# Kernel tuning notes

Measured on AMD Instinct MI355X. Metric: run time of the kernel, lower is better.

The kernel has to match this reference:

```python
import jax, jax.numpy as jnp
from jax import lax
import numpy as np

D_MODEL = 1024
BATCH = 8
SEQ = 2048
DEPTH = 1
DEC_BATCH = 128
DEC_SEQ = 4

N_META = 16
EPS = 1e-6
H_A = 8
DK_A = 128
DV_A = 128
D_QK_A = H_A * DK_A
D_A = H_A * DV_A
CONV_W = 4
GDN_CHUNK = 64
GDN_QKV = 2 * D_QK_A + D_A
H_B = 16
N_B = 64
D_B = H_B * N_B
LORA_W = 64
LORA_A = 64
GN_EPS = N_B * 1e-5
RWKV_SHIFT = 3 * D_B + LORA_W + LORA_A + D_B
OFF_GDN_QKV = 0
OFF_GDN_A = OFF_GDN_QKV + GDN_QKV
OFF_GDN_B = OFF_GDN_A + H_A
OFF_GDN_Z = OFF_GDN_B + H_A
OFF_RWKV = OFF_GDN_Z + D_A
OFF_GATE = OFF_RWKV + RWKV_SHIFT
D_IN = OFF_GATE + 2 * D_MODEL


def rmsnorm(x, w):
    xf = x.astype(jnp.float32)
    xf = xf * lax.rsqrt(jnp.mean(xf * xf, axis=-1, keepdims=True) + EPS)
    return (xf * w.astype(jnp.float32)).astype(x.dtype)


def l2norm(x):
    return x * lax.rsqrt(jnp.sum(x * x, axis=-1, keepdims=True) + 1e-6)


def gdn_chunked(q, k, v, g, beta, s0, chunk):
    B, T, H, DK = q.shape
    DV = v.shape[-1]
    n = T // chunk

    def to_chunks(t):
        return jnp.moveaxis(t.reshape((B, n, chunk) + t.shape[2:]), 3, 2)

    q, k, v, g, beta = (to_chunks(t) for t in (q, k, v, g, beta))
    gc = jnp.cumsum(g, axis=-1)
    tril = jnp.tril(jnp.ones((chunk, chunk), dtype=bool))
    strict = jnp.tril(jnp.ones((chunk, chunk), dtype=bool), k=-1)
    diff = gc[..., :, None] - gc[..., None, :]
    decay = jnp.where(tril, jnp.exp(jnp.where(tril, diff, 0.0)), 0.0)
    k_beta = k * beta[..., None]
    v_beta = v * beta[..., None]
    lower = jnp.where(strict, jnp.einsum('bnhik,bnhjk->bnhij', k_beta, k) * decay, 0.0)
    eye = jnp.eye(chunk, dtype=q.dtype)
    t_inv = lax.linalg.triangular_solve(eye + lower, jnp.broadcast_to(eye, lower.shape),
                                        left_side=True, lower=True)
    u = jnp.einsum('bnhij,bnhjv->bnhiv', t_inv, v_beta)
    w = jnp.einsum('bnhij,bnhjk->bnhik', t_inv, k_beta * jnp.exp(gc)[..., None])
    qk = jnp.where(tril, jnp.einsum('bnhik,bnhjk->bnhij', q, k) * decay, 0.0)
    g_last = gc[..., -1]
    k_tail = k * jnp.exp(g_last[..., None] - gc)[..., None]

    def step(s, inp):
        q_c, gc_c, u_c, w_c, qk_c, gl_c, kt_c = inp
        v_new = u_c - jnp.einsum('bhck,bhkv->bhcv', w_c, s)
        o = (jnp.einsum('bhck,bhkv->bhcv', q_c * jnp.exp(gc_c)[..., None], s)
             + jnp.einsum('bhij,bhjv->bhiv', qk_c, v_new))
        s = s * jnp.exp(gl_c)[..., None, None] + jnp.einsum('bhck,bhcv->bhkv', kt_c, v_new)
        return s, o

    xs = tuple(jnp.moveaxis(t, 1, 0) for t in (q, gc, u, w, qk, g_last, k_tail))
    s, o = lax.scan(step, s0, xs)
    o = jnp.transpose(o, (1, 0, 3, 2, 4)).reshape(B, T, H, DV)
    return o, s


def rwkv7_scan(r, w_log, k, v, kk, a, s0):
    def step(s, inp):
        r_t, w_t, k_t, v_t, kk_t, a_t = inp
        sa = jnp.einsum('bhvk,bhk->bhv', s, kk_t)
        s = (s * jnp.exp(w_t)[:, :, None, :] - sa[..., None] * (kk_t * a_t)[:, :, None, :]
             + v_t[..., None] * k_t[:, :, None, :])
        y = jnp.einsum('bhvk,bhk->bhv', s, r_t)
        return s, y

    xs = tuple(jnp.moveaxis(t, 1, 0) for t in (r, w_log, k, v, kk, a))
    s, ys = lax.scan(step, s0, xs)
    return jnp.moveaxis(ys, 0, 1), s


def hybrid_layer(x, x_prev, conv_buf, s_gdn, s_rwkv, front_pad, chunk,
                 ln1_w, w_in, gdn_conv_w, gdn_a_log, gdn_dt_bias, gdn_norm_w, w_out_a,
                 rwkv_mu, rwkv_w0, rwkv_w2, rwkv_a0, rwkv_a2, rwkv_k_k, rwkv_k_a, rwkv_r_k,
                 rwkv_gn_w, rwkv_gn_b, w_out_b, w_out):
    f32 = jnp.float32
    B, T, _ = x.shape
    h = rmsnorm(x, ln1_w)
    p = jnp.einsum('btd,de->bte', h, w_in)

    qkv_raw = p[..., OFF_GDN_QKV:OFF_GDN_A]
    conv_in = jnp.concatenate([conv_buf.astype(p.dtype), qkv_raw], axis=1)
    qkv = conv_in[:, 0:T] * gdn_conv_w[0]
    for i in range(1, CONV_W):
        qkv = qkv + conv_in[:, i:i + T] * gdn_conv_w[i]
    qkv = jax.nn.silu(qkv.astype(f32))
    q = l2norm(qkv[..., :D_QK_A].reshape(B, T, H_A, DK_A)) * (DK_A ** -0.5)
    k = l2norm(qkv[..., D_QK_A:2 * D_QK_A].reshape(B, T, H_A, DK_A))
    v = qkv[..., 2 * D_QK_A:].reshape(B, T, H_A, DV_A)
    g = -jnp.exp(gdn_a_log.astype(f32)) * jax.nn.softplus(
        p[..., OFF_GDN_A:OFF_GDN_B].astype(f32) + gdn_dt_bias.astype(f32))
    beta = jax.nn.sigmoid(p[..., OFF_GDN_B:OFF_GDN_Z].astype(f32))
    pad4 = ((0, 0), (front_pad, 0), (0, 0), (0, 0))
    pad3 = ((0, 0), (front_pad, 0), (0, 0))
    o_a, s_gdn_new = gdn_chunked(jnp.pad(q, pad4), jnp.pad(k, pad4), jnp.pad(v, pad4),
                                 jnp.pad(g, pad3), jnp.pad(beta, pad3), s_gdn.astype(f32), chunk)
    o_a = o_a[:, front_pad:]
    z_a = p[..., OFF_GDN_Z:OFF_RWKV].astype(f32).reshape(B, T, H_A, DV_A)
    o_a = rmsnorm(o_a, gdn_norm_w) * jax.nn.silu(z_a)
    branch_a = jnp.einsum('bte,ed->btd', o_a.reshape(B, T, D_A).astype(x.dtype), w_out_a)

    w_b = w_in[:, OFF_RWKV:OFF_GATE]
    pb = p[..., OFF_RWKV:OFF_GATE]
    pb_first = jnp.einsum('bd,de->be', x_prev.astype(h.dtype), w_b)
    pb_prev = jnp.concatenate([pb_first[:, None].astype(pb.dtype), pb[:, :-1]], axis=1)
    mix = (pb + rwkv_mu * (pb_prev - pb)).astype(f32)
    r = mix[..., 0:D_B]
    kb = mix[..., D_B:2 * D_B]
    vb = mix[..., 2 * D_B:3 * D_B]
    wd = mix[..., 3 * D_B:3 * D_B + LORA_W]
    ad = mix[..., 3 * D_B + LORA_W:3 * D_B + LORA_W + LORA_A]
    z_b = mix[..., 3 * D_B + LORA_W + LORA_A:]
    w_raw = rwkv_w0.astype(f32) + jnp.tanh(wd) @ rwkv_w2.astype(f32)
    w_log = -jnp.exp(-jax.nn.softplus(-w_raw) - 0.5)
    a = jax.nn.sigmoid(rwkv_a0.astype(f32) + ad @ rwkv_a2.astype(f32))
    kk = l2norm((kb * rwkv_k_k.astype(f32)).reshape(B, T, H_B, N_B))
    kb = kb * (1.0 + (a - 1.0) * rwkv_k_a.astype(f32))
    r4 = r.reshape(B, T, H_B, N_B)
    k4 = kb.reshape(B, T, H_B, N_B)
    v4 = vb.reshape(B, T, H_B, N_B)
    y, s_rwkv_new = rwkv7_scan(r4, w_log.reshape(B, T, H_B, N_B), k4, v4, kk,
                               a.reshape(B, T, H_B, N_B), s_rwkv.astype(f32))
    mu = jnp.mean(y, axis=-1, keepdims=True)
    var = jnp.mean(jnp.square(y - mu), axis=-1, keepdims=True)
    yn = (y - mu) * lax.rsqrt(var + GN_EPS)
    yn = yn.reshape(B, T, D_B) * rwkv_gn_w.astype(f32) + rwkv_gn_b.astype(f32)
    bonus = jnp.sum(r4 * k4 * rwkv_r_k.astype(f32), axis=-1, keepdims=True) * v4
    o_b = (yn + bonus.reshape(B, T, D_B)) * jax.nn.silu(z_b)
    branch_b = jnp.einsum('bte,ed->btd', o_b.astype(x.dtype), w_out_b)

    gates = jax.nn.sigmoid(p[..., OFF_GATE:].astype(f32))
    merged = gates[..., :D_MODEL] * branch_a.astype(f32) + gates[..., D_MODEL:] * branch_b.astype(f32)
    x_new = x + jnp.einsum('btd,de->bte', merged.astype(x.dtype), w_out)
    new_state = (s_gdn_new.astype(x.dtype), conv_in[:, T:].astype(x.dtype),
                 s_rwkv_new.astype(x.dtype), h[:, -1])
    return x_new, new_state


def setup_inputs(seed: int = 0) -> dict:
    key = jax.random.key(seed)
    ks = jax.random.split(key, 32)
    f32 = jnp.float32
    nrm = lambda i, shape, s: (jax.random.normal(ks[i], shape, f32) * s)
    dt = jnp.exp(jax.random.uniform(ks[10], (DEPTH, H_A), f32, np.log(1e-3), np.log(1e-1)))
    return {
        "x_prompt": nrm(0, (BATCH, SEQ, D_MODEL), 1.0),
        "x_sample": nrm(1, (DEC_BATCH, DEC_SEQ, D_MODEL), 1.0),
        "state_gdn": nrm(2, (DEPTH, DEC_BATCH, H_A, DK_A, DV_A), 0.1),
        "state_gdn_conv": nrm(3, (DEPTH, DEC_BATCH, CONV_W - 1, GDN_QKV), 1.0),
        "state_rwkv": nrm(4, (DEPTH, DEC_BATCH, H_B, N_B, N_B), 0.1),
        "state_shift": nrm(5, (DEPTH, DEC_BATCH, D_MODEL), 1.0),
        "meta_tokens": nrm(6, (N_META, D_MODEL), 1.0),
        "ln1_w": 1.0 + nrm(7, (DEPTH, D_MODEL), 0.02),
        "w_in": nrm(8, (DEPTH, D_MODEL, D_IN), D_MODEL ** -0.5),
        "gdn_conv_w": nrm(9, (DEPTH, CONV_W, GDN_QKV), CONV_W ** -0.5),
        "gdn_a_log": jnp.log(jax.random.uniform(ks[11], (DEPTH, H_A), f32, 1.0, 16.0)),
        "gdn_dt_bias": dt + jnp.log(-jnp.expm1(-dt)),
        "gdn_norm_w": 1.0 + nrm(12, (DEPTH, DV_A), 0.02),
        "w_out_a": nrm(13, (DEPTH, D_A, D_MODEL), D_A ** -0.5),
        "rwkv_mu": jax.random.uniform(ks[14], (DEPTH, RWKV_SHIFT), f32, 0.0, 1.0),
        "rwkv_w0": jax.random.uniform(ks[15], (DEPTH, D_B), f32, -5.0, 0.5),
        "rwkv_w2": nrm(16, (DEPTH, LORA_W, D_B), 0.1),
        "rwkv_a0": nrm(17, (DEPTH, D_B), 0.1),
        "rwkv_a2": nrm(18, (DEPTH, LORA_A, D_B), 0.1),
        "rwkv_k_k": 0.85 + nrm(19, (DEPTH, D_B), 0.02),
        "rwkv_k_a": 1.0 + nrm(20, (DEPTH, D_B), 0.02),
        "rwkv_r_k": nrm(21, (DEPTH, H_B, N_B), 0.1),
        "rwkv_gn_w": 1.0 + nrm(22, (DEPTH, D_B), 0.02),
        "rwkv_gn_b": nrm(23, (DEPTH, D_B), 0.01),
        "w_out_b": nrm(24, (DEPTH, D_B, D_MODEL), D_B ** -0.5),
        "w_out": nrm(25, (DEPTH, D_MODEL, D_MODEL), D_MODEL ** -0.5),
        "lnf_w": 1.0 + nrm(26, (D_MODEL,), 0.02),
    }


def reference(x_prompt, x_sample, state_gdn, state_gdn_conv, state_rwkv, state_shift,
              meta_tokens, ln1_w, w_in, gdn_conv_w, gdn_a_log, gdn_dt_bias, gdn_norm_w, w_out_a,
              rwkv_mu, rwkv_w0, rwkv_w2, rwkv_a0, rwkv_a2, rwkv_k_k, rwkv_k_a, rwkv_r_k,
              rwkv_gn_w, rwkv_gn_b, w_out_b, w_out, lnf_w):
    dt = x_prompt.dtype
    bp = x_prompt.shape[0]
    xp = jnp.concatenate([jnp.broadcast_to(meta_tokens.astype(dt)[None], (bp, N_META, D_MODEL)),
                          x_prompt], axis=1)
    xs = x_sample
    front_pad = (-N_META) % GDN_CHUNK
    prompt_states = []
    sample_states = []
    for l in range(DEPTH):
        lw = (ln1_w[l], w_in[l], gdn_conv_w[l], gdn_a_log[l], gdn_dt_bias[l], gdn_norm_w[l], w_out_a[l],
              rwkv_mu[l], rwkv_w0[l], rwkv_w2[l], rwkv_a0[l], rwkv_a2[l], rwkv_k_k[l], rwkv_k_a[l],
              rwkv_r_k[l], rwkv_gn_w[l], rwkv_gn_b[l], w_out_b[l], w_out[l])
        xp, st_p = hybrid_layer(xp, jnp.zeros((bp, D_MODEL), dt),
                                jnp.zeros((bp, CONV_W - 1, GDN_QKV), dt),
                                jnp.zeros((bp, H_A, DK_A, DV_A), dt),
                                jnp.zeros((bp, H_B, N_B, N_B), dt),
                                front_pad, GDN_CHUNK, *lw)
        xs, st_s = hybrid_layer(xs, state_shift[l], state_gdn_conv[l], state_gdn[l], state_rwkv[l],
                                0, xs.shape[1], *lw)
# ... rest of the reference not shown
```

## Files before the change

### kernel.hip

```cpp
#include <hip/hip_runtime.h>
#include <hip/hip_cooperative_groups.h>
#include <cstdio>
namespace cg = cooperative_groups;

#define LAS __attribute__((address_space(3)))
typedef unsigned short bf16_t;
typedef short bf16x8 __attribute__((ext_vector_type(8)));
typedef float f32x4 __attribute__((ext_vector_type(4)));
typedef unsigned u32x4 __attribute__((ext_vector_type(4)));
typedef unsigned u32x2 __attribute__((ext_vector_type(2)));

constexpr int D = 1024;
constexpr int NBATCH = 8, SEQ = 2048, NMETA = 16, DECB = 128, DECT = 4;
constexpr int XROWS = NBATCH * SEQ;
constexpr int EX_SAMP = 16, EX_SHIFT = 528, EX_END = 656;
constexpr int HROWS = 17152, HTILES = 67;
constexpr int NSEG = 8, SEGTOK = SEQ / NSEG;
constexpr int CPS = SEGTOK / 64;
constexpr int TPB = SEGTOK / 256;
constexpr int LT_PROMPT = NBATCH * TPB;
constexpr int LEX0 = LT_PROMPT * 256;
constexpr int LROWS = LEX0 + 768;
constexpr int NP = 10496, NPB = 8448, NT_IN = 41, NT_PB = 33;
constexpr int C_A = 3072, C_B = 3080, C_Z = 3088, C_RW = 4112, C_GATE_REF = 8336;
constexpr int RW_SHIFT = 4224;

constexpr size_t O_YP = 0, O_YS = 16777216, O_GDN_P = 17301504, O_CONV_P = 18350080, O_RWKV_P = 18423808, O_SHIFT_P = 18948096,
                 O_GDN_S = 18956288, O_CONV_S = 35733504, O_RWKV_S = 36913152, O_SHIFT_S = 45301760;

constexpr size_t al256(size_t x) { return (x + 255) & ~(size_t)255; }
constexpr size_t WS_WT_IN = 0;
constexpr size_t WS_WT_A = al256(WS_WT_IN + (size_t)NP * D * 2);
constexpr size_t WS_WT_B = al256(WS_WT_A + (size_t)D * D * 2);
constexpr size_t WS_WT_O = al256(WS_WT_B + (size_t)D * D * 2);
constexpr size_t WS_H = al256(WS_WT_O + (size_t)D * D * 2);
constexpr size_t WS_OB = al256(WS_H + (size_t)HROWS * D * 2);
constexpr size_t WS_P = al256(WS_OB + (size_t)HROWS * D * 2);
constexpr size_t WS_ORAW = al256(WS_P + (size_t)LROWS * NPB * 2);
constexpr size_t WS_YRAW = al256(WS_ORAW + (size_t)LROWS * D * 4);
constexpr size_t WS_C0 = al256(WS_YRAW + (size_t)LROWS * D * 4);
constexpr size_t WS_C1 = al256(WS_C0 + (size_t)LROWS * D * 2);
constexpr size_t WS_GEX = al256(WS_C1 + (size_t)LROWS * D * 2);
constexpr size_t WS_CHALO = al256(WS_GEX + (size_t)768 * 2048 * 2);
constexpr size_t WS_PHALO = al256(WS_CHALO + (size_t)2 * NBATCH * 3 * NPB * 2);
constexpr size_t WS_PK = al256(WS_PHALO + (size_t)2 * NBATCH * NPB * 2);
constexpr int PK_CONVW = 0, PK_ALOG = 12288, PK_DTB = 12296, PK_NORMW = 12304, PK_MU = 12432, PK_W0 = 16656, PK_W2 = 17680, PK_A0 = 83216, PK_A2 = 84240,
              PK_KK = 149776, PK_KA = 150800, PK_RK = 151824, PK_GNW = 152848, PK_GNB = 153872, PK_LNF = 154896, PK_END = 155920;
constexpr size_t WS_BAR = al256(WS_PK + (size_t)PK_END * 4);
constexpr size_t WS_W2T = al256(WS_BAR + 16384);
constexpr size_t WS_A2T = al256(WS_W2T + 131072);
constexpr size_t WS_GP = al256(WS_A2T + 131072);
constexpr int GP_AP = 0, GP_QH = 32768, GP_KH = 49152, GP_OH = 81920, GP_EGL = 98304, GP_G = 98560, GP_STRIDE = 114944;
constexpr int RP_AP = 0, RP_RH = 8192, RP_KH = 16384, RP_YH = 24576, RP_C1 = 32768, RP_C0 = 40960, RP_PC = 49152, RP_STRIDE = 49408;
constexpr size_t WS_RP = al256(WS_GP + (size_t)(CPS + 1) * 64 * GP_STRIDE);
constexpr size_t WS_END = al256(WS_RP + (size_t)(CPS + 1) * 128 * RP_STRIDE);
constexpr size_t WS_MG = WS_GP;
static_assert((size_t)HROWS * D * 2 <= WS_END - WS_GP, "MERGED must fit in the prep records");
static_assert((size_t)HROWS * D * 4 <= (size_t)LROWS * NPB * 2 + 2 * (size_t)LROWS * D * 4, "TMP must fit in P+ORAW+YRAW");
static_assert(WS_END <= (size_t)268435456, "workspace");

constexpr int LDS_TOTAL = 163840;
struct Params { const float* in[27]; float* out; unsigned char* ws; };

__device__ __forceinline__ float bf2f(bf16_t v) { return __uint_as_float(((unsigned)v) << 16); }
typedef __bf16 bf16n2 __attribute__((ext_vector_type(2)));
typedef float f32n2 __attribute__((ext_vector_type(2)));
__device__ __forceinline__ unsigned cvt_pk_bf16(float lo, float hi) { const f32n2 v = {lo, hi}; return __builtin_bit_cast(unsigned, __builtin_convertvector(v, bf16n2)); }
__device__ __forceinline__ unsigned pk2(float lo, float hi) { return cvt_pk_bf16(lo, hi); }
__device__ __forceinline__ unsigned f2bf(float f) { return cvt_pk_bf16(f, 0.f) & 0xffffu; }
__device__ __forceinline__ float sigm(float x) { return __builtin_amdgcn_rcpf(1.f + __expf(-x)); }
__device__ __forceinline__ float silu_(float x) { return x * __builtin_amdgcn_rcpf(1.f + __expf(-x)); }
__device__ __forceinline__ float softplus_(float x) { return fmaxf(x, 0.f) + log1pf(expf(-fabsf(x))); }
__device__ __forceinline__ float wave_sum(float v) {
#pragma unroll
    for (int o = 1; o < 64; o <<= 1) v += __shfl_xor(v, o);
    return v;
}
__device__ __forceinline__ void unpack8(const u32x4 rw, float (&x)[8]) {
    x[0] = __uint_as_float(rw.x << 16); x[1] = __uint_as_float(rw.x & 0xffff0000u); x[2] = __uint_as_float(rw.y << 16); x[3] = __uint_as_float(rw.y & 0xffff0000u);
    x[4] = __uint_as_float(rw.z << 16); x[5] = __uint_as_float(rw.z & 0xffff0000u); x[6] = __uint_as_float(rw.w << 16); x[7] = __uint_as_float(rw.w & 0xffff0000u); }
__device__ __forceinline__ u32x4 pack8(const float (&x)[8]) { return (u32x4){pk2(x[0], x[1]), pk2(x[2], x[3]), pk2(x[4], x[5]), pk2(x[6], x[7])}; }

__device__ __forceinline__ int otid() { int t = threadIdx.x; asm volatile("" : "+v"(t)); return t; }
__device__ __forceinline__ int obid() { int t = blockIdx.x; asm volatile("" : "+s"(t)); return t; }
__device__ __forceinline__ float tanh_(float x) { const float e = __expf(2.f * x); return 1.f - 2.f * __builtin_amdgcn_rcpf(e + 1.f); }
template <int CTRL> __device__ __forceinline__ float dppf(float x) { return __builtin_bit_cast(float, __builtin_amdgcn_mov_dpp(__builtin_bit_cast(int, x), CTRL, 0xf, 0xf, true)); }
__device__ __forceinline__ float rowsum16(float x) { x += dppf<0x128>(x); x += dppf<0x124>(x); x += dppf<0x122>(x); x += dppf<0x121>(x); return x; }


#define XB_TMO      128
#define XB_XCNT(j)  (256  + 64 * (j))
#define XB_XSUB(j)  (1280 + 64 * (j))
#define XB_XGEN(j)  (2304 + 64 * (j))
#define XB_TOP      3328
#define XB_TOPGEN   3392
#define XCD_BAR_WORDS 3456
#define XB_SPIN_CAP (1u << 22)
__device__ __forceinline__ unsigned xb_ld(unsigned* p)              { return __hip_atomic_load(p, __ATOMIC_RELAXED, __HIP_MEMORY_SCOPE_AGENT); }
__device__ __forceinline__ unsigned xb_add(unsigned* p, unsigned v) { return __hip_atomic_fetch_add(p, v, __ATOMIC_RELAXED, __HIP_MEMORY_SCOPE_AGENT); }
__device__ __forceinline__ unsigned xb_xcc_id() { return (unsigned)__builtin_amdgcn_s_getreg((3 << 11) | 20) & 0xFu; }
#define XB_SPIN(cond, bar) do { unsigned _sp = 0; while (cond) { __builtin_amdgcn_s_sleep(1); \
    if ((++_sp & 255u) == 0u) { if (xb_ld(&(bar)[XB_TMO])) break; if (_sp > XB_SPIN_CAP) { atomicAdd(&(bar)[XB_TMO], 1u); break; } } } } while (0)
// ... 80 lines not shown
#define PG8_STAGE(bufoff, gbase, voff) do { _Pragma("unroll") for (int _i = 0; _i < 2; ++_i) \
        __builtin_amdgcn_global_load_lds((const unsigned*)((const char*)(gbase) + (voff)[_i]), (LAS unsigned*)(lds + (bufoff) + ldsw + _i * 8192), 16, 0, 0); } while (0)
#define PG8_LDA(dst, b, h) do { _Pragma("unroll") for (int m = 0; m < 4; ++m) _Pragma("unroll") for (int k = 0; k < 2; ++k) dst[m][k] = *(const LAS bf16x8*)(lds + PG8_SA(b, h) + aoff + m * 2048 + k * 1024); } while (0)
#define PG8_LDB(dst, b, h) do { _Pragma("unroll") for (int n = 0; n < 2; ++n) _Pragma("unroll") for (int k = 0; k < 2; ++k) dst[n][k] = *(const LAS bf16x8*)(lds + PG8_SB(b, h) + boff + n * 2048 + k * 1024); } while (0)
#define PG8_MMA(ai, bj, At, Bt) do { __builtin_amdgcn_s_setprio(1); _Pragma("unroll") for (int m = 0; m < 4; ++m) _Pragma("unroll") for (int n = 0; n < 2; ++n) _Pragma("unroll") for (int k = 0; k < 2; ++k) \
        acc[ai][bj][m][n] = __builtin_amdgcn_mfma_f32_16x16x32_bf16(Bt[n][k], At[m][k], acc[ai][bj][m][n], 0, 0, 0); __builtin_amdgcn_s_setprio(0); } while (0)
#define PG8_WAIT_V(n) asm volatile("s_waitcnt vmcnt(" #n ")" ::: "memory")
#define PG8_WAIT_L(n) asm volatile("s_waitcnt lgkmcnt(" #n ")" ::: "memory")
#define PG8_BAR __builtin_amdgcn_s_barrier()
#define PG8_SCHED __builtin_amdgcn_sched_barrier(0)
    Unit cur, nxt; int ui = 0;
    if (!S.next(0, cur)) return;
    f32x4 acc[2][2][4][2];
#pragma unroll
    for (int a = 0; a < 2; ++a)
#pragma unroll
        for (int b = 0; b < 2; ++b)
#pragma unroll
            for (int m = 0; m < 4; ++m)
#pragma unroll
                for (int n = 0; n < 2; ++n) acc[a][b][m][n] = (f32x4){0.f, 0.f, 0.f, 0.f};
    bf16x8 At[4][2], B0[2][2], B1[2][2];
    const char* cA = S.a_ptr(cur); const char* cB = S.b_ptr(cur);
    PG8_STAGE(PG8_SB(0, 0), cB, voffB); PG8_STAGE(PG8_SA(0, 0), cA, voffA); PG8_STAGE(PG8_SB(0, 1), cB + hstep, voffB); PG8_STAGE(PG8_SA(0, 1), cA + hstep, voffA);
    if (wr == 1) PG8_BAR;
    PG8_WAIT_V(4); PG8_BAR;
    PG8_STAGE(PG8_SB(1, 0), cB + kstep, voffB); PG8_STAGE(PG8_SA(1, 0), cA + kstep, voffA); PG8_STAGE(PG8_SB(1, 1), cB + hstep + kstep, voffB);
    PG8_WAIT_V(6); PG8_BAR;
    for (;;) {
        const bool has_next = S.next(ui + 1, nxt);
        const char* nA = has_next ? S.a_ptr(nxt) : cA; const char* nB = has_next ? S.b_ptr(nxt) : cB;
        for (int t = 0; t < nt; t += 2) {
            const bool last = (t == nt - 2);
            const char* a1 = cA + (size_t)(t + 1) * kstep;
            const char* a2 = last ? nA : cA + (size_t)(t + 2) * kstep; const char* b2 = last ? nB : cB + (size_t)(t + 2) * kstep;
            const char* a3 = a2 + kstep; const char* b3 = b2 + kstep;
            PG8_LDB(B0, 0, 0); PG8_SCHED; PG8_LDA(At, 0, 0); PG8_STAGE(PG8_SA(1, 1), a1 + hstep, voffA);
            PG8_WAIT_L(8); PG8_BAR; PG8_WAIT_L(0); PG8_MMA(0, 0, At, B0); PG8_BAR; PG8_SCHED;
            PG8_LDB(B1, 0, 1); PG8_STAGE(PG8_SB(0, 0), b2, voffB);
            PG8_BAR; PG8_WAIT_L(0); PG8_MMA(0, 1, At, B1); PG8_BAR;
            PG8_LDA(At, 0, 1); PG8_STAGE(PG8_SA(0, 0), a2, voffA);
            PG8_BAR; PG8_WAIT_L(0); PG8_MMA(1, 0, At, B0); PG8_BAR; PG8_SCHED;
            PG8_STAGE(PG8_SB(0, 1), b2 + hstep, voffB);
            PG8_WAIT_V(6); PG8_BAR; PG8_MMA(1, 1, At, B1); PG8_BAR;
            PG8_LDB(B0, 1, 0); PG8_SCHED; PG8_LDA(At, 1, 0); PG8_STAGE(PG8_SA(0, 1), a2 + hstep, voffA);
            PG8_WAIT_L(8); PG8_BAR; PG8_WAIT_L(0); PG8_MMA(0, 0, At, B0); PG8_BAR; PG8_SCHED;
            PG8_LDB(B1, 1, 1); PG8_STAGE(PG8_SB(1, 0), b3, voffB);
            PG8_BAR; PG8_WAIT_L(0); PG8_MMA(0, 1, At, B1); PG8_BAR;
            PG8_LDA(At, 1, 1); PG8_STAGE(PG8_SA(1, 0), a3, voffA);
            PG8_BAR; PG8_WAIT_L(0); PG8_MMA(1, 0, At, B0); PG8_BAR; PG8_SCHED;
            PG8_STAGE(PG8_SB(1, 1), b3 + hstep, voffB);
            PG8_WAIT_V(6); PG8_BAR; PG8_MMA(1, 1, At, B1); PG8_BAR;
        }
        E(acc, cur, wr, wc, fr, fq);
        if (!has_next) break;
        if (!E.keep(cur)) {
#pragma unroll
        for (int a = 0; a < 2; ++a)
#pragma unroll
            for (int b = 0; b < 2; ++b)
#pragma unroll
                for (int m = 0; m < 4; ++m)
#pragma unroll
                    for (int n = 0; n < 2; ++n) acc[a][b][m][n] = (f32x4){0.f, 0.f, 0.f, 0.f};
        }
        cur = nxt; cA = nA; cB = nB; ++ui;
    }
    PG8_WAIT_V(0);
    if (wr == 0) PG8_BAR;
    PG8_BAR;
#undef PG8_SA
#undef PG8_SB
#undef PG8_STAGE
#undef PG8_LDA
#undef PG8_LDB
#undef PG8_MMA
#undef PG8_WAIT_V
#undef PG8_WAIT_L
#undef PG8_BAR
#undef PG8_SCHED
}
}
using pg8::Unit;

struct SchedIn {
    pg8::OrderBase ob; int seg; const char* A; const char* B;
    __device__ bool next(int i, Unit& u) const { return ob.nextb(i, u); }
    __device__ const char* a_ptr(const Unit& u) const {
        const int gt = u.pm < LT_PROMPT ? ((u.pm / TPB) * (SEQ / 256) + seg * TPB + (u.pm % TPB)) : (XROWS / 256 + (u.pm - LT_PROMPT));
        return A + (size_t)gt * 256 * D * 2; }
    __device__ const char* b_ptr(const Unit& u) const { return B + (size_t)u.pn * 256 * D * 2; }
};
struct SchedAB {
    pg8::OrderBase ob; int pm0, wfix; const char* A0; const char* A1; const char* B0; const char* B1;
    __device__ bool next(int i, Unit& u) const { const bool ok = wfix < 0 ? ob.nextb(i >> 1, u) : ob.nextb(i, u); u.pm += pm0; u.w = wfix < 0 ? (i & 1) : wfix; return ok; }
    __device__ const char* a_ptr(const Unit& u) const { return (u.w ? A1 : A0) + (size_t)u.pm * 256 * D * 2; }
    __device__ const char* b_ptr(const Unit& u) const { return (u.w ? B1 : B0) + (size_t)u.pn * 256 * D * 2; }
};
struct SchedO {
    pg8::OrderBase ob; int pm0; const char* A; const char* B;
    __device__ bool next(int i, Unit& u) const { const bool ok = ob.nextb(i, u); u.pm += pm0; return ok; }
    __device__ const char* a_ptr(const Unit& u) const { return A + (size_t)u.pm * 256 * D * 2; }
    __device__ const char* b_ptr(const Unit& u) const { return B + (size_t)u.pn * 256 * D * 2; }
};

struct EpiIn {
    static constexpr bool PERM = true;
    bf16_t* P; bf16_t* gex; float* out; int seg;
    __device__ __forceinline__ bool keep(const Unit&) const { return false; }
    __device__ __forceinline__ void operator()(const f32x4 (&acc)[2][2][4][2], const Unit& u, int wr, int wc, int fr, int fq) const {
        const int lr0 = u.pm * 256 + wr * 64 + fr;
        const int c0 = u.pn * 256 + wc * 32 + 8 * fq;
#pragma unroll
        for (int ai = 0; ai < 2; ++ai)
#pragma unroll
            for (int m = 0; m < 4; ++m) {
                const int lr = lr0 + ai * 128 + m * 16;
                bf16_t* rowp;
                if (u.pn < NT_PB) rowp = P + (size_t)lr * NPB + c0;
                else if (lr < LEX0) { const int b = lr / SEGTOK; const size_t grow = (size_t)b * SEQ + seg * SEGTOK + (lr % SEGTOK); rowp = (bf16_t*)(out + O_YP + grow * D) + (c0 - NPB); }
                else rowp = gex + (size_t)(lr - LEX0) * 2048 + (c0 - NPB);
#pragma unroll
                for (int bj = 0; bj < 2; ++bj) { const f32x4 v0 = acc[ai][bj][m][0], v1 = acc[ai][bj][m][1];
                    u32x4 w; w.x = cvt_pk_bf16(v0[0], v0[1]); w.y = cvt_pk_bf16(v0[2], v0[3]); w.z = cvt_pk_bf16(v1[0], v1[1]); w.w = cvt_pk_bf16(v1[2], v1[3]);
                    *(u32x4*)(rowp + bj * 128) = w; }
            }
    }
};
struct EpiAB {
    static constexpr bool PERM = true;
    bf16_t* tmp; bf16_t* merged; const bf16_t* gex; const float* out; int pairmode;
    __device__ __forceinline__ bool keep(const Unit& u) const { return pairmode && u.w == 0; }
    __device__ __forceinline__ void operator()(f32x4 (&acc)[2][2][4][2], const Unit& u, int wr, int wc, int fr, int fq) const {
        const int row0 = u.pm * 256 + wr * 64 + fr, col0 = u.pn * 256 + wc * 32 + 8 * fq;
        if (pairmode) {
#pragma unroll
            for (int ai = 0; ai < 2; ++ai) {
                const bf16_t* g0[4];
#pragma unroll
                for (int m = 0; m < 4; ++m) { const int grow = row0 + ai * 128 + m * 16;
                    g0[m] = (grow < XROWS) ? (const bf16_t*)(out + O_YP + (size_t)grow * D) : (gex + (size_t)(grow - XROWS) * 2048); }
#pragma unroll
                for (int mp = 0; mp < 2; ++mp) {
                u32x4 gbv[2][2], gav[2][2];
#pragma unroll
                for (int mm = 0; mm < 2; ++mm)
#pragma unroll
                    for (int bj = 0; bj < 2; ++bj) { gbv[mm][bj] = *(const u32x4*)(g0[2 * mp + mm] + D + col0 + bj * 128); gav[mm][bj] = (u.w == 0) ? *(const u32x4*)(g0[2 * mp + mm] + col0 + bj * 128) : gbv[mm][bj]; }
#pragma unroll
                for (int mm = 0; mm < 2; ++mm)
#pragma unroll
                    for (int bj = 0; bj < 2; ++bj) { const int m = 2 * mp + mm;
                        float gb[8]; unpack8(gbv[mm][bj], gb);
                        float eb[8];
#pragma unroll
                        for (int e = 0; e < 8; ++e) eb[e] = 1.f + fminf(__expf(-gb[e]), 1e18f);
                        if (u.w == 0) {
                            float ga[8]; unpack8(gav[mm][bj], ga);
#pragma unroll
                            for (int e = 0; e < 4; ++e) { acc[ai][bj][m][0][e] *= sigm(ga[e]) * eb[e]; acc[ai][bj][m][1][e] *= sigm(ga[4 + e]) * eb[4 + e]; }
                        } else {
                            float v[8];
#pragma unroll
                            for (int e = 0; e < 4; ++e) { v[e] = acc[ai][bj][m][0][e] * __builtin_amdgcn_rcpf(eb[e]); v[4 + e] = acc[ai][bj][m][1][e] * __builtin_amdgcn_rcpf(eb[4 + e]); }
                            const int grow = row0 + ai * 128 + m * 16;
                            *(u32x4*)(merged + (size_t)grow * D + col0 + bj * 128) = pack8(v);
                        }
                    }
                asm volatile("" ::: "memory");
                }
            }
            return;
        }
#pragma unroll
        for (int ai = 0; ai < 2; ++ai)
#pragma unroll
            for (int m = 0; m < 4; ++m) {
                const int grow = row0 + ai * 128 + m * 16;
                const bf16_t* g0 = (grow < XROWS) ? (const bf16_t*)(out + O_YP + (size_t)grow * D) : (gex + (size_t)(grow - XROWS) * 2048);
#pragma unroll
                for (int bj = 0; bj < 2; ++bj) {
                    const int c = col0 + bj * 128;
                    float g[8]; unpack8(*(const u32x4*)(g0 + u.w * D + c), g);
                    const f32x4 v0 = acc[ai][bj][m][0], v1 = acc[ai][bj][m][1];
                    float v[8] = {v0[0] * sigm(g[0]), v0[1] * sigm(g[1]), v0[2] * sigm(g[2]), v0[3] * sigm(g[3]), v1[0] * sigm(g[4]), v1[1] * sigm(g[5]), v1[2] * sigm(g[6]), v1[3] * sigm(g[7])};
                    bf16_t* tp = tmp + (size_t)grow * D + c;
                    if (u.w == 0) *(u32x4*)tp = pack8(v);
                    else { float t[8]; unpack8(*(const u32x4*)tp, t);
#pragma unroll
                        for (int e = 0; e < 8; ++e) v[e] += t[e];
                        *(u32x4*)(merged + (size_t)grow * D + c) = pack8(v); }
                }
            }
    }
};
struct EpiO {
    static constexpr bool PERM = false;
    float* out; const float* xp; const float* xs;
    __device__ __forceinline__ bool keep(const Unit&) const { return false; }
    __device__ __forceinline__ void operator()(const f32x4 (&acc)[2][2][4][2], const Unit& u, int wr, int wc, int fr, int fq) const {
        const int row0 = u.pm * 256 + wr * 64 + fr, col0 = u.pn * 256 + wc * 32 + 4 * fq;
#pragma unroll
        for (int ai = 0; ai < 2; ++ai) {
            const float* xr[4]; float* yr[4]; bool ok[4];
#pragma unroll
            for (int m = 0; m < 4; ++m) {
                const int grow = row0 + ai * 128 + m * 16;
                ok[m] = true;
                if (grow < XROWS) { xr[m] = xp + (size_t)grow * D; yr[m] = out + O_YP + (size_t)grow * D; }
                else { const int e = grow - XROWS; ok[m] = !(e < EX_SAMP || e >= EX_SHIFT); const int es = ok[m] ? e - EX_SAMP : 0; xr[m] = xs + (size_t)es * D; yr[m] = out + O_YS + (size_t)es * D; }
            }
#pragma unroll
            for (int mp = 0; mp < 2; ++mp) {
                f32x4 xv[2][2][2];
#pragma unroll
                for (int mm = 0; mm < 2; ++mm)
#pragma unroll
                    for (int bj = 0; bj < 2; ++bj)
#pragma unroll
                        for (int n = 0; n < 2; ++n) xv[mm][bj][n] = *(const f32x4*)(xr[2 * mp + mm] + col0 + bj * 128 + n * 16);
#pragma unroll
                for (int mm = 0; mm < 2; ++mm) { const int m = 2 * mp + mm;
                    if (ok[m]) {
#pragma unroll
                        for (int bj = 0; bj < 2; ++bj)
#pragma unroll
                            for (int n = 0; n < 2; ++n) *(f32x4*)(yr[m] + col0 + bj * 128 + n * 16) = xv[mm][bj][n] + acc[ai][bj][m][n];
                    } }
                asm volatile("" ::: "memory");
            }
        }
    }
};

__device__ __forceinline__ void p0_row(const Params& p, int r, int lane) {
    bf16_t* hrow = (bf16_t*)(p.ws + WS_H) + (size_t)r * D;
    const float* src = nullptr; bool norm = true; float* sh = nullptr;
    if (r < XROWS) { src = p.in[0] + (size_t)r * D; if ((r & (SEQ - 1)) == SEQ - 1) sh = p.out + O_SHIFT_P + (size_t)(r / SEQ) * D; }
    else { const int e = r - XROWS;
        if (e < EX_SAMP) src = p.in[6] + (size_t)e * D;
        else if (e < EX_SHIFT) { src = p.in[1] + (size_t)(e - EX_SAMP) * D; if (((e - EX_SAMP) & 3) == 3) sh = p.out + O_SHIFT_S + (size_t)((e - EX_SAMP) >> 2) * D; }
        else if (e < EX_END) { src = p.in[5] + (size_t)(e - EX_SHIFT) * D; norm = false; } }
    u32x2* o8 = (u32x2*)hrow + lane;
    if (!src) {
#pragma unroll
        for (int j = 0; j < 4; ++j) o8[64 * j] = (u32x2){0u, 0u};
        return; }
    const f32x4* xr = (const f32x4*)src + lane;
    f32x4 v[4]; float ss = 0.f;
#pragma unroll
    for (int j = 0; j < 4; ++j) { v[j] = xr[64 * j]; ss += v[j][0] * v[j][0] + v[j][1] * v[j][1] + v[j][2] * v[j][2] + v[j][3] * v[j][3]; }
    if (norm) {
        const float rs = __builtin_amdgcn_rsqf(wave_sum(ss) * (1.f / D) + 1e-6f);
        const f32x4* wr = (const f32x4*)p.in[7] + lane;
#pragma unroll
        for (int j = 0; j < 4; ++j) v[j] = v[j] * rs * wr[64 * j];
    }
#pragma unroll
    for (int j = 0; j < 4; ++j) { o8[64 * j] = (u32x2){pk2(v[j][0], v[j][1]), pk2(v[j][2], v[j][3])}; if (sh) ((f32x4*)sh)[lane + 64 * j] = v[j]; }
}
template <int MODE> __device__ __forceinline__ void p0_tr_item(const float* W, int N, bf16_t* WT, float* scr, int kb, int nb, int lane) {
    const int k0 = 64 * kb, n0 = 32 * nb;
    const int l8 = lane & 7, r8 = lane >> 3;
    const int nn = n0 + 4 * l8;
    int srcc = nn;
    if (MODE == 1) srcc = nn < C_GATE_REF ? nn : (nn < NPB ? -1 : nn - (NPB - C_GATE_REF));
    f32x4 v[8];
#pragma unroll
    for (int i = 0; i < 8; ++i) { const int kk = 8 * i + r8; v[i] = srcc >= 0 ? *(const f32x4*)(W + (size_t)(k0 + kk) * N + srcc) : (f32x4){0.f, 0.f, 0.f, 0.f}; }
#pragma unroll
    for (int i = 0; i < 8; ++i) { const int kk = 8 * i + r8; float* d = scr + kk * 33 + 4 * l8; d[0] = v[i][0]; d[1] = v[i][1]; d[2] = v[i][2]; d[3] = v[i][3]; }
    asm volatile("s_waitcnt lgkmcnt(0)" ::: "memory");
    const int c = lane & 7;
#pragma unroll
    for (int j = 0; j < 4; ++j) { const int n = (lane >> 3) + 8 * j; const float* s = scr + (8 * c) * 33 + n;
        u32x4 o; o.x = pk2(s[0 * 33], s[1 * 33]); o.y = pk2(s[2 * 33], s[3 * 33]); o.z = pk2(s[4 * 33], s[5 * 33]); o.w = pk2(s[6 * 33], s[7 * 33]);
        *(u32x4*)(WT + (size_t)(n0 + n) * D + k0 + 8 * c) = o; }
    asm volatile("s_waitcnt lgkmcnt(0)" ::: "memory");
}
__device__ __forceinline__ void h_rows_pair(const Params& p, int r, int r1, bool has1, int lane, const f32x4 (&wv)[4]) {
    const f32x4* x0 = (const f32x4*)(p.in[0] + (size_t)r * D) + lane; const f32x4* x1 = (const f32x4*)(p.in[0] + (size_t)(has1 ? r1 : r) * D) + lane;
    f32x4 a[4], b[4]; float s0 = 0.f, s1 = 0.f;
#pragma unroll
    for (int j = 0; j < 4; ++j) { a[j] = x0[64 * j]; b[j] = x1[64 * j]; }
// ... 1093 lines not shown
        for (int q = 0; q < 4; ++q) { const int rq = r + q * NGW; has[q] = rq < NR; xr[q] = (f32x4*)(p.out + (size_t)(has[q] ? rq : r) * D) + lane; }
#pragma unroll
        for (int q = 0; q < 4; ++q)
#pragma unroll
            for (int j = 0; j < 4; ++j) v[q][j] = xr[q][64 * j];
#pragma unroll
        for (int q = 0; q < 4; ++q) { float s0 = 0.f;
#pragma unroll
            for (int j = 0; j < 4; ++j) s0 += v[q][j][0] * v[q][j][0] + v[q][j][1] * v[q][j][1] + v[q][j][2] * v[q][j][2] + v[q][j][3] * v[q][j][3];
            ss[q] = s0; }
#pragma unroll
        for (int q = 0; q < 4; ++q) { const float qs = __builtin_amdgcn_rsqf(wave_sum(ss[q]) * (1.f / D) + 1e-6f);
            if (has[q]) {
#pragma unroll
                for (int j = 0; j < 4; ++j) xr[q][64 * j] = v[q][j] * qs * wv[j]; } }
    }
}

__global__ __launch_bounds__(512, 2) void hybrid_mega(Params p) {
    extern __shared__ __attribute__((aligned(16))) unsigned char smem[];
    cg::grid_group grid = cg::this_grid();
    LAS unsigned char* lds = (LAS unsigned char*)smem;
    const int G = gridDim.x;
    volatile LAS unsigned* xst = (volatile LAS unsigned*)(lds + (LDS_TOTAL - 16));
    if (threadIdx.x == 0) { xst[0] = 0u; xst[1] = 0u; }
    __syncthreads();
    (void)xcd_barrier_post((unsigned*)(p.ws + WS_BAR), xst);
    if (G == 0x7fffffff) grid.sync();
#define GSYNC() do { XcdBarrier xb_; xb_.bar = (unsigned*)(p.ws + WS_BAR); xb_.x = xb_xcc_id(); xb_.st = (volatile LAS unsigned*)((LAS unsigned char*)smem + (LDS_TOTAL - 16)); xcd_barrier(xb_); } while (0)

#ifndef ONLY
#define ONLY 0
#endif
#define EN(x) (ONLY == 0 || ONLY == (x))
    if (EN(1)) phase0(p, smem);
    GSYNC();
#pragma unroll 1
    for (int it = 0; it <= NSEG + 2; ++it) {
        const int xblk = obid() - (G - 12);
        const bool xrole = xblk >= 0;
        if (it > 0 && it <= NSEG && EN(3)) phase2(p, it - 1, smem);
        if ((((it == 2 || it == 3) && xrole) || it == NSEG + 1) && EN(5)) {
            const bool ex = it <= 3;
            SchedAB S; S.ob.init(ex ? 3 : XROWS / 256, 4, ex ? 12 : G, ex ? xblk : obid()); S.pm0 = ex ? XROWS / 256 : 0; S.wfix = ex ? it - 2 : -1;
            S.A0 = (const char*)(p.ws + WS_H); S.A1 = (const char*)(p.ws + WS_OB); S.B0 = (const char*)(p.ws + WS_WT_A); S.B1 = (const char*)(p.ws + WS_WT_B);
            EpiAB E; E.tmp = ex ? (bf16_t*)(p.ws + WS_YRAW) - (size_t)XROWS * D : (bf16_t*)(p.ws + WS_P); E.merged = ex ? (bf16_t*)(p.ws + WS_C0) - (size_t)XROWS * D : (bf16_t*)(p.ws + WS_MG);
            E.gex = (const bf16_t*)(p.ws + WS_GEX); E.out = p.out; E.pairmode = ex ? 0 : 1;
            pg8::gemm_phase<EpiAB, SchedAB>(lds, D, S, E);
        }
        if (((it == 4 && xrole) || it == NSEG + 2) && EN(6)) {
            const bool ex = it == 4;
            SchedO S; S.ob.init(ex ? 3 : XROWS / 256, 4, ex ? 12 : G, ex ? xblk : obid()); S.pm0 = ex ? XROWS / 256 : 0;
            S.A = ex ? (const char*)((bf16_t*)(p.ws + WS_C0) - (size_t)XROWS * D) : (const char*)(p.ws + WS_MG); S.B = (const char*)(p.ws + WS_WT_O);
            EpiO E; E.out = p.out; E.xp = p.in[0]; E.xs = p.in[1];
            pg8::gemm_phase<EpiO, SchedO>(lds, D, S, E);
        }
        const bool xphase = it >= 2 && it <= 4;
        if (it < NSEG && EN(2) && !(xphase && xrole)) {
            const int seg = it;
            const int Gp = xphase ? G - 12 : G;
            const int cidx = it > 0 ? (obid() + (Gp >> 1)) % Gp : obid();
            SchedIn S; S.ob.init(seg == 0 ? LT_PROMPT + 3 : LT_PROMPT, NT_IN, Gp, cidx); S.seg = seg; S.A = (const char*)(p.ws + WS_H); S.B = (const char*)(p.ws + WS_WT_IN);
            EpiIn E; E.P = (bf16_t*)(p.ws + WS_P); E.gex = (bf16_t*)(p.ws + WS_GEX); E.out = p.out; E.seg = seg;
            pg8::gemm_phase<EpiIn, SchedIn>(lds, D, S, E);
        }
        {
            const int hlo = 208, hhi = (it >= 2 && it <= 4) ? G - 12 : G;
            if (it >= 1 && it + 1 < NSEG && obid() >= hlo && obid() < hhi) { const int t0 = otid(); h_rows_segs(p, it + 1, it + 2, (obid() - hlo) * 8 + (t0 >> 6), (hhi - hlo) * 8, t0 & 63); }
        }
        GSYNC();
        if (it < NSEG) {
            if (EN(8)) { phase_gprep(p, it, smem); phase_rprep(p, it, smem); }
            if (it == 1 && EN(4)) phase25(p, 0);
            GSYNC();
        }
    }
    if (EN(7)) phase_final(p);
}

extern "C" void kernel_launch(void* const* d_in, const int* in_sizes, int n_in, void* d_out, int out_size, void* d_ws, size_t ws_size, hipStream_t stream) {
    static int grid_blocks = 0;
    constexpr int LDS_BYTES = LDS_TOTAL;
    if (grid_blocks == 0) {
        if (n_in != 27 || ws_size < WS_END) { fprintf(stderr, "kernel_launch: unexpected n_in %d / ws %zu (need %zu)\n", n_in, ws_size, (size_t)WS_END); grid_blocks = -1; return; }
        if (hipFuncSetAttribute((const void*)hybrid_mega, hipFuncAttributeMaxDynamicSharedMemorySize, LDS_BYTES) != hipSuccess) { fprintf(stderr, "kernel_launch: hipFuncSetAttribute failed\n"); grid_blocks = -1; return; }
        int dev = 0, cus = 0, per_cu = 0;
        hipGetDevice(&dev);
        hipDeviceGetAttribute(&cus, hipDeviceAttributeMultiprocessorCount, dev);
        hipOccupancyMaxActiveBlocksPerMultiprocessor(&per_cu, (const void*)hybrid_mega, 512, LDS_BYTES);
        if (per_cu < 1) { fprintf(stderr, "kernel_launch: occupancy query says %d blocks/CU\n", per_cu); per_cu = 1; }
        (void)hipGetLastError();
        grid_blocks = cus;
    }
    if (grid_blocks < 0) return;
    Params p{};
    for (int i = 0; i < 27; ++i) p.in[i] = (const float*)d_in[i];
    p.out = (float*)d_out; p.ws = (unsigned char*)d_ws;
    if (hipMemsetAsync((unsigned char*)d_ws + WS_BAR, 0, 16384, stream) != hipSuccess) { fprintf(stderr, "kernel_launch: memset of the barrier words failed\n"); return; }
    void* args[] = {&p};
    hipError_t e = hipLaunchCooperativeKernel((const void*)hybrid_mega, dim3(grid_blocks), dim3(512), args, LDS_BYTES, stream);
    if (e != hipSuccess) fprintf(stderr, "cooperative launch failed: %s (grid %d)\n", hipGetErrorString(e), grid_blocks);
}
```

Baseline: 1.375 ms.

## Fuse final RMSNorm into output-projection GEMM epilogue via cross-block row-sum exchange

The output-projection epilogue now adds the residual, computes partial per-row sums of squares, and publishes them to a global exchange buffer. It then spins on a per-row-tile counter until all four column tiles have reported, and writes the final RMSNorm-scaled output directly. This removes the separate phase_final pass and its grid sync, saving a full read and write of the output. In exchange it adds an inter-block spin-wait that relies on all four column tiles of a row tile being co-resident. The per-tile counters must also start at zero on every launch.

```diff
diff --git a/kernel.hip b/kernel.hip
--- a/kernel.hip
+++ b/kernel.hip
@@ -47,7 +47,9 @@
 constexpr int PK_CONVW = 0, PK_ALOG = 12288, PK_DTB = 12296, PK_NORMW = 12304, PK_MU = 12432, PK_W0 = 16656, PK_W2 = 17680, PK_A0 = 83216, PK_A2 = 84240,
               PK_KK = 149776, PK_KA = 150800, PK_RK = 151824, PK_GNW = 152848, PK_GNB = 153872, PK_LNF = 154896, PK_END = 155920;
 constexpr size_t WS_BAR = al256(WS_PK + (size_t)PK_END * 4);
-constexpr size_t WS_W2T = al256(WS_BAR + 16384);
+constexpr int BAR_CNT_OFF = 14336;
+constexpr size_t WS_XCH = al256(WS_BAR + 16384);
+constexpr size_t WS_W2T = al256(WS_XCH + (size_t)HTILES * 256 * 4 * 4);
 constexpr size_t WS_A2T = al256(WS_W2T + 131072);
 constexpr size_t WS_GP = al256(WS_A2T + 131072);
 constexpr int GP_AP = 0, GP_QH = 32768, GP_KH = 49152, GP_OH = 81920, GP_EGL = 98304, GP_G = 98560, GP_STRIDE = 114944;
@@ -234,7 +236,7 @@
             PG8_STAGE(PG8_SB(1, 1), b3 + hstep, voffB);
             PG8_WAIT_V(6); PG8_BAR; PG8_MMA(1, 1, At, B1); PG8_BAR;
         }
-        E(acc, cur, wr, wc, fr, fq);
+        if (!Epi::AFTER_DRAIN) E(acc, cur, wr, wc, fr, fq);
         if (!has_next) break;
         if (!E.keep(cur)) {
 #pragma unroll
@@ -251,6 +253,7 @@
     PG8_WAIT_V(0);
     if (wr == 0) PG8_BAR;
     PG8_BAR;
+    if (Epi::AFTER_DRAIN) E.fused(acc, cur, wr, wc, fr, fq, lds);
 #undef PG8_SA
 #undef PG8_SB
 #undef PG8_STAGE
@@ -287,7 +290,8 @@
 };
 
 struct EpiIn {
-    static constexpr bool PERM = true;
+    static constexpr bool PERM = true, AFTER_DRAIN = false;
+    __device__ __forceinline__ void fused(f32x4 (&)[2][2][4][2], const Unit&, int, int, int, int, LAS unsigned char*) const {}
     bf16_t* P; bf16_t* gex; float* out; int seg;
     __device__ __forceinline__ bool keep(const Unit&) const { return false; }
     __device__ __forceinline__ void operator()(const f32x4 (&acc)[2][2][4][2], const Unit& u, int wr, int wc, int fr, int fq) const {
@@ -310,7 +314,8 @@
     }
 };
 struct EpiAB {
-    static constexpr bool PERM = true;
+    static constexpr bool PERM = true, AFTER_DRAIN = false;
+    __device__ __forceinline__ void fused(f32x4 (&)[2][2][4][2], const Unit&, int, int, int, int, LAS unsigned char*) const {}
     bf16_t* tmp; bf16_t* merged; const bf16_t* gex; const float* out; int pairmode;
     __device__ __forceinline__ bool keep(const Unit& u) const { return pairmode && u.w == 0; }
     __device__ __forceinline__ void operator()(f32x4 (&acc)[2][2][4][2], const Unit& u, int wr, int wc, int fr, int fq) const {
@@ -377,41 +382,71 @@
     }
 };
 struct EpiO {
-    static constexpr bool PERM = false;
-    float* out; const float* xp; const float* xs;
+    static constexpr bool PERM = false, AFTER_DRAIN = true;
+    float* out; const float* xp; const float* xs; const float* lnf; float* xch; unsigned* cnt;
     __device__ __forceinline__ bool keep(const Unit&) const { return false; }
-    __device__ __forceinline__ void operator()(const f32x4 (&acc)[2][2][4][2], const Unit& u, int wr, int wc, int fr, int fq) const {
-        const int row0 = u.pm * 256 + wr * 64 + fr, col0 = u.pn * 256 + wc * 32 + 4 * fq;
+    __device__ __forceinline__ void operator()(const f32x4 (&)[2][2][4][2], const Unit&, int, int, int, int) const {}
+    __device__ __forceinline__ void fused(f32x4 (&acc)[2][2][4][2], const Unit& u, int wr, int wc, int fr, int fq, LAS unsigned char* lds) const {
+        float* part = (float*)lds; float* rstd = part + 1024;
+        const int tid = otid();
+        const int lrow0 = wr * 64 + fr, row0 = u.pm * 256 + lrow0, col0 = u.pn * 256 + wc * 32 + 4 * fq;
 #pragma unroll
         for (int ai = 0; ai < 2; ++ai) {
-            const float* xr[4]; float* yr[4]; bool ok[4];
 #pragma unroll
             for (int m = 0; m < 4; ++m) {
                 const int grow = row0 + ai * 128 + m * 16;
-                ok[m] = true;
-                if (grow < XROWS) { xr[m] = xp + (size_t)grow * D; yr[m] = out + O_YP + (size_t)grow * D; }
-                else { const int e = grow - XROWS; ok[m] = !(e < EX_SAMP || e >= EX_SHIFT); const int es = ok[m] ? e - EX_SAMP : 0; xr[m] = xs + (size_t)es * D; yr[m] = out + O_YS + (size_t)es * D; }
+                const float* xr;
+                if (grow < XROWS) xr = xp + (size_t)grow * D;
+                else { const int e = grow - XROWS; const int es = (e < EX_SAMP || e >= EX_SHIFT) ? 0 : e - EX_SAMP; xr = xs + (size_t)es * D; }
+                f32x4 xv[2][2];
+#pragma unroll
+                for (int bj = 0; bj < 2; ++bj)
+#pragma unroll
+                    for (int n = 0; n < 2; ++n) xv[bj][n] = *(const f32x4*)(xr + col0 + bj * 128 + n * 16);
+                float sq = 0.f;
+#pragma unroll
+                for (int bj = 0; bj < 2; ++bj)
+#pragma unroll
+                    for (int n = 0; n < 2; ++n) { const f32x4 v = xv[bj][n] + acc[ai][bj][m][n]; acc[ai][bj][m][n] = v; sq += v[0] * v[0] + v[1] * v[1] + v[2] * v[2] + v[3] * v[3]; }
+                sq += __shfl_xor(sq, 16); sq += __shfl_xor(sq, 32);
+                if (fq == 0) part[(lrow0 + ai * 128 + m * 16) * 4 + wc] = sq;
             }
-#pragma unroll
-            for (int mp = 0; mp < 2; ++mp) {
-                f32x4 xv[2][2][2];
-#pragma unroll
-                for (int mm = 0; mm < 2; ++mm)
-#pragma unroll
-                    for (int bj = 0; bj < 2; ++bj)
-#pragma unroll
-                        for (int n = 0; n < 2; ++n) xv[mm][bj][n] = *(const f32x4*)(xr[2 * mp + mm] + col0 + bj * 128 + n * 16);
-#pragma unroll
-                for (int mm = 0; mm < 2; ++mm) { const int m = 2 * mp + mm;
-                    if (ok[m]) {
-#pragma unroll
-                        for (int bj = 0; bj < 2; ++bj)
-#pragma unroll
-                            for (int n = 0; n < 2; ++n) *(f32x4*)(yr[m] + col0 + bj * 128 + n * 16) = xv[mm][bj][n] + acc[ai][bj][m][n];
-                    } }
-                asm volatile("" ::: "memory");
-            }
-        }
+        }
+        __syncthreads();
+        if (tid < 256) { const f32x4 q = *(const f32x4*)(part + tid * 4);
+            __hip_atomic_store(xch + ((size_t)u.pm * 256 + tid) * 4 + u.pn, q[0] + q[1] + q[2] + q[3], __ATOMIC_RELAXED, __HIP_MEMORY_SCOPE_AGENT); }
+        asm volatile("s_waitcnt vmcnt(0)" ::: "memory");
+        __syncthreads();
+        if (tid == 0) {
+            __hip_atomic_fetch_add(cnt + u.pm, 1u, __ATOMIC_RELAXED, __HIP_MEMORY_SCOPE_AGENT);
+            unsigned spins = 0;
+            while (__hip_atomic_load(cnt + u.pm, __ATOMIC_RELAXED, __HIP_MEMORY_SCOPE_AGENT) < 4u && ++spins < (1u << 22)) __builtin_amdgcn_s_sleep(1);
+        }
+        __syncthreads();
+        if (tid < 256) { const float* xq = xch + ((size_t)u.pm * 256 + tid) * 4; float sm = 0.f;
+#pragma unroll
+            for (int j = 0; j < 4; ++j) sm += __hip_atomic_load(xq + j, __ATOMIC_RELAXED, __HIP_MEMORY_SCOPE_AGENT);
+            rstd[tid] = __builtin_amdgcn_rsqf(sm * (1.f / D) + 1e-6f); }
+        __syncthreads();
+        f32x4 wv[2][2];
+        asm volatile("" ::: "memory");
+#pragma unroll
+        for (int bj = 0; bj < 2; ++bj)
+#pragma unroll
+            for (int n = 0; n < 2; ++n) wv[bj][n] = *(const f32x4*)(lnf + col0 + bj * 128 + n * 16);
+#pragma unroll
+        for (int ai = 0; ai < 2; ++ai)
+#pragma unroll
+            for (int m = 0; m < 4; ++m) { const int lr = lrow0 + ai * 128 + m * 16, grow = u.pm * 256 + lr;
+                float* yr;
+                if (grow < XROWS) yr = out + O_YP + (size_t)grow * D;
+                else { const int e = grow - XROWS; if (e < EX_SAMP || e >= EX_SHIFT) continue; yr = out + O_YS + (size_t)(e - EX_SAMP) * D; }
+                const float rs = rstd[lr];
+#pragma unroll
+                for (int bj = 0; bj < 2; ++bj)
+#pragma unroll
+                    for (int n = 0; n < 2; ++n) *(f32x4*)(yr + col0 + bj * 128 + n * 16) = acc[ai][bj][m][n] * rs * wv[bj][n]; }
+        __syncthreads();
     }
 };
 
@@ -1611,7 +1646,7 @@
             const bool ex = it == 4;
             SchedO S; S.ob.init(ex ? 3 : XROWS / 256, 4, ex ? 12 : G, ex ? xblk : obid()); S.pm0 = ex ? XROWS / 256 : 0;
             S.A = ex ? (const char*)((bf16_t*)(p.ws + WS_C0) - (size_t)XROWS * D) : (const char*)(p.ws + WS_MG); S.B = (const char*)(p.ws + WS_WT_O);
-            EpiO E; E.out = p.out; E.xp = p.in[0]; E.xs = p.in[1];
+            EpiO E; E.out = p.out; E.xp = p.in[0]; E.xs = p.in[1]; E.lnf = (const float*)(p.ws + WS_PK) + PK_LNF; E.xch = (float*)(p.ws + WS_XCH); E.cnt = (unsigned*)(p.ws + WS_BAR + BAR_CNT_OFF);
             pg8::gemm_phase<EpiO, SchedO>(lds, D, S, E);
         }
         const bool xphase = it >= 2 && it <= 4;
@@ -1627,14 +1662,13 @@
             const int hlo = 208, hhi = (it >= 2 && it <= 4) ? G - 12 : G;
             if (it >= 1 && it + 1 < NSEG && obid() >= hlo && obid() < hhi) { const int t0 = otid(); h_rows_segs(p, it + 1, it + 2, (obid() - hlo) * 8 + (t0 >> 6), (hhi - hlo) * 8, t0 & 63); }
         }
-        GSYNC();
+        if (it <= NSEG + 1) GSYNC();
         if (it < NSEG) {
             if (EN(8)) { phase_gprep(p, it, smem); phase_rprep(p, it, smem); }
             if (it == 1 && EN(4)) phase25(p, 0);
             GSYNC();
         }
     }
-    if (EN(7)) phase_final(p);
 }
 
 extern "C" void kernel_launch(void* const* d_in, const int* in_sizes, int n_in, void* d_out, int out_size, void* d_ws, size_t ws_size, hipStream_t stream) {
```

Measured after the change: 1.356 ms. Within noise of the previous version (-1.4%).
